# Performance work log

Hardware: AMD Instinct MI355X
Metric: run time of the kernel (lower is better)

Reference implementation:

```python
import math
import jax, jax.numpy as jnp
from jax import lax
import numpy as np


D_MODEL = 1024
BATCH = 8
SEQ = 4096
DEPTH = 2

GRID_W = 64
CTX_LEN = 256
N_MIXERS = 4
GROUP_WIDTH = D_MODEL // N_MIXERS
MIX_WIDTH = N_MIXERS * GROUP_WIDTH
Q_BLOCK = 128
CHUNK = 128
ROPE_THETA = 10000.0
NORM_EPS = 1e-6
FFN_RES = 0.5
D_FF = ((8 * D_MODEL // 3 + 127) // 128) * 128
N_MOD = 9

A_HEADS = 4
A_V_DIM = GROUP_WIDTH // A_HEADS
A_QK_DIM = A_V_DIM // 2
B_HEADS = 4
B_KV_HEADS = 2
B_HEAD_DIM = GROUP_WIDTH // B_HEADS
C_GROUPS = 4
C_GROUP_DIM = GROUP_WIDTH // C_GROUPS
D_HEADS = 4
D_V_DIM = GROUP_WIDTH // D_HEADS
D_NOPE_DIM = D_V_DIM
D_ROPE_DIM = D_V_DIM // 2
D_Q_RANK = D_MODEL // 4
D_KV_RANK = D_MODEL // 8

IN_SIZES = (A_HEADS * 2 * A_QK_DIM, A_HEADS * 2 * A_QK_DIM, A_HEADS * A_V_DIM,
            B_HEADS * B_HEAD_DIM, B_KV_HEADS * B_HEAD_DIM, B_KV_HEADS * B_HEAD_DIM,
            GROUP_WIDTH, GROUP_WIDTH,
            D_Q_RANK, D_KV_RANK, D_ROPE_DIM)
IN_WIDTH = (2 * A_HEADS * 2 * A_QK_DIM + A_HEADS * A_V_DIM + B_HEADS * B_HEAD_DIM
            + 2 * B_KV_HEADS * B_HEAD_DIM + 2 * GROUP_WIDTH + D_Q_RANK + D_KV_RANK + D_ROPE_DIM)


def rms_norm(x, g):
    xf = x.astype(jnp.float32)
    y = xf * lax.rsqrt(jnp.mean(xf * xf, axis=-1, keepdims=True) + NORM_EPS)
    return (y * g.astype(jnp.float32)).astype(x.dtype)


def layer_norm(x, g, b):
    xf = x.astype(jnp.float32)
    mu = jnp.mean(xf, axis=-1, keepdims=True)
    xc = xf - mu
    y = xc * lax.rsqrt(jnp.mean(xc * xc, axis=-1, keepdims=True) + NORM_EPS)
    return (y * g.astype(jnp.float32) + b.astype(jnp.float32)).astype(x.dtype)


def split_cols(p, sizes):
    idx = [int(i) for i in np.cumsum(sizes)[:-1]]
    return jnp.split(p, idx, axis=-1)


def swiglu(h, w1, w2):
    g, u = jnp.split(h @ w1, 2, axis=-1)
    return (jax.nn.silu(g) * u) @ w2


def lambda_init(layer_idx):
    return 0.8 - 0.6 * math.exp(-0.3 * layer_idx)


def axial_rope_tables(n_rows, rot_dim):
    rows = jnp.repeat(jnp.arange(n_rows, dtype=jnp.float32), GRID_W)
    cols = jnp.tile(jnp.arange(GRID_W, dtype=jnp.float32), n_rows)
    axis_dim = rot_dim // 2
    inv_freq = ROPE_THETA ** (-jnp.arange(0, axis_dim, 2, dtype=jnp.float32) / axis_dim)
    ang_r = rows[:, None] * inv_freq[None, :]
    ang_c = cols[:, None] * inv_freq[None, :]
    return (jnp.cos(ang_r), jnp.sin(ang_r), jnp.cos(ang_c), jnp.sin(ang_c))


def apply_rope_axis(x, cos, sin):
    half = x.shape[-1] // 2
    shp = (1, x.shape[1]) + (1,) * (x.ndim - 3) + (half,)
    cos = cos.reshape(shp)
    sin = sin.reshape(shp)
    xf = x.astype(jnp.float32)
    x1, x2 = xf[..., :half], xf[..., half:]
    return jnp.concatenate([x1 * cos - x2 * sin, x2 * cos + x1 * sin], axis=-1).astype(x.dtype)


def apply_rope_2d(x, tabs):
    cr, sr, cc, sc = tabs
    a = x.shape[-1] // 2
    return jnp.concatenate([apply_rope_axis(x[..., :a], cr, sr),
                            apply_rope_axis(x[..., a:], cc, sc)], axis=-1)


def sweep_query_blocks(fn, q):
    b, s = q.shape[:2]
    nb = s // Q_BLOCK
    qb = jnp.moveaxis(q.reshape((b, nb, Q_BLOCK) + q.shape[2:]), 1, 0)
    out = jnp.moveaxis(lax.map(fn, qb), 0, 1)
    return out.reshape((b, s) + out.shape[3:])


def diff_core(q, k, v, lam, scale):
    s = jnp.einsum('bqhmd,bkhmd->bhmqk', q, k).astype(jnp.float32) * scale
    p = jax.nn.softmax(s, axis=-1)
    w = p[:, :, 0] - lam * p[:, :, 1]
    return jnp.einsum('bhqk,bkhd->bqhd', w.astype(v.dtype), v)


def gqa_core(q, k, v, scale):
    s = jnp.einsum('bqhgd,bkhd->bhgqk', q, k).astype(jnp.float32) * scale
    p = jax.nn.softmax(s, axis=-1).astype(v.dtype)
    return jnp.einsum('bhgqk,bkhd->bqhgd', p, v)


def diff_attention_group(pc, pl, lam_vecs, g_subln, lam_init, rope, need_ctx):
    def heads(q, k, v):
        b, s = q.shape[:2]
        return (q.reshape(b, s, A_HEADS, 2, A_QK_DIM), k.reshape(b, s, A_HEADS, 2, A_QK_DIM),
                v.reshape(b, s, A_HEADS, A_V_DIM))
    qc, kc, vc = heads(*pc)
    ql, kl, vl = heads(*pl)
    ql = apply_rope_2d(ql, rope)
    kl = apply_rope_2d(kl, rope)
    lv = lam_vecs.astype(jnp.float32)
    lam = jnp.exp(jnp.sum(lv[0] * lv[1])) - jnp.exp(jnp.sum(lv[2] * lv[3])) + lam_init
    scale = A_QK_DIM ** -0.5
    k_all = jnp.concatenate([kc, kl], axis=1)
    v_all = jnp.concatenate([vc, vl], axis=1)
    o_lat = sweep_query_blocks(lambda qb: diff_core(qb, k_all, v_all, lam, scale), ql)

    def finish(o):
        b, s = o.shape[:2]
        return (rms_norm(o, g_subln) * (1.0 - lam_init)).reshape(b, s, A_HEADS * A_V_DIM)
    o_ctx = finish(diff_core(qc, kc, vc, lam, scale)) if need_ctx else None
    return o_ctx, finish(o_lat)


def gqa_group(pc, pl, g_qn, g_kn, rope, need_ctx):
    def heads(q, k, v):
        b, s = q.shape[:2]
        q = rms_norm(q.reshape(b, s, B_HEADS, B_HEAD_DIM), g_qn)
        k = rms_norm(k.reshape(b, s, B_KV_HEADS, B_HEAD_DIM), g_kn)
        return q, k, v.reshape(b, s, B_KV_HEADS, B_HEAD_DIM)
    qc, kc, vc = heads(*pc)
    ql, kl, vl = heads(*pl)
    ql = apply_rope_2d(ql, rope)
    kl = apply_rope_2d(kl, rope)
    n_rep = B_HEADS // B_KV_HEADS

    def group(q):
        return q.reshape(q.shape[:2] + (B_KV_HEADS, n_rep, B_HEAD_DIM))

    def flat(o):
        return o.reshape(o.shape[:2] + (B_HEADS * B_HEAD_DIM,))
    scale = B_HEAD_DIM ** -0.5
    k_all = jnp.concatenate([kc, kl], axis=1)
    v_all = jnp.concatenate([vc, vl], axis=1)
    o_lat = sweep_query_blocks(lambda qb: gqa_core(qb, k_all, v_all, scale), group(ql))
    o_ctx = flat(gqa_core(group(qc), kc, vc, scale)) if need_ctx else None
    return o_ctx, flat(o_lat)


def chunk_gmlp(u, v, w_sp, b_sp, ln_g, ln_b):
    u = jax.nn.gelu(u)
    v = layer_norm(jax.nn.gelu(v), ln_g, ln_b)
    b, s, _ = v.shape
    vr = v.reshape(b, s // CHUNK, CHUNK, C_GROUPS, C_GROUP_DIM)
    mixed = jnp.einsum('gpq,bnqgc->bnpgc', w_sp, vr) + b_sp.T[None, None, :, :, None]
    return u * mixed.reshape(b, s, C_GROUPS * C_GROUP_DIM)


def mla_group(pc, pl, g_qa, w_uq, g_kva, w_ukv, rope, need_ctx):
    def expand(cq, ckv, kr):
        b, s = cq.shape[:2]
        q = (rms_norm(cq, g_qa) @ w_uq).reshape(b, s, D_HEADS, D_NOPE_DIM + D_ROPE_DIM)
        kv = (rms_norm(ckv, g_kva) @ w_ukv).reshape(b, s, D_HEADS, D_NOPE_DIM + D_V_DIM)
        return (q[..., :D_NOPE_DIM], q[..., D_NOPE_DIM:], kv[..., :D_NOPE_DIM],
                kv[..., D_NOPE_DIM:], kr[:, :, None, :])

    def assemble(qn, qr, kn, kr):
        q = jnp.concatenate([qn, qr], axis=-1)[:, :, :, None, :]
        k = jnp.concatenate([kn, jnp.broadcast_to(kr, kn.shape[:3] + (D_ROPE_DIM,))], axis=-1)
        return q, k
    qn_c, qr_c, kn_c, v_c, kr_c = expand(*pc)
    qn_l, qr_l, kn_l, v_l, kr_l = expand(*pl)
    qr_l = apply_rope_2d(qr_l, rope)
    kr_l = apply_rope_2d(kr_l, rope)
    q_c, k_c = assemble(qn_c, qr_c, kn_c, kr_c)
    q_l, k_l = assemble(qn_l, qr_l, kn_l, kr_l)
    scale = (D_NOPE_DIM + D_ROPE_DIM) ** -0.5

    def flat(o):
        return o.reshape(o.shape[:2] + (D_HEADS * D_V_DIM,))
    k_all = jnp.concatenate([k_c, k_l], axis=1)
    v_all = jnp.concatenate([v_c, v_l], axis=1)
    o_lat = sweep_query_blocks(lambda qb: gqa_core(qb, k_all, v_all, scale), q_l)
    o_ctx = flat(gqa_core(q_c, k_c, v_c, scale)) if need_ctx else None
    return o_ctx, flat(o_lat)


def trunk_layer(x_ctx, x_lat, mod_ctx, mod_lat, params, ropes, lam_init, need_ctx):
    (g_pre, g_post, w_ffn1_in, w_ffn1_out, w_ffn2_in, w_ffn2_out, w_in, w_out,
     lam_vecs, g_subln, g_qnorm, g_knorm, w_spatial, b_spatial, ln_g, ln_b,
     g_q_a, w_uq, g_kv_a, w_ukv) = params
    rope_a, rope_b, rope_d = ropes

    def mod(m, i):
        return m[:, i, None, :]

    def pre(xs, m, j):
        return rms_norm(xs, g_pre[j]) * (1.0 + mod(m, 3 * j + 1)) + mod(m, 3 * j)

    def post(xs, y, m, j, w):
        return xs + w * mod(m, 3 * j + 2) * rms_norm(y, g_post[j])

    x_ctx = post(x_ctx, swiglu(pre(x_ctx, mod_ctx, 0), w_ffn1_in, w_ffn1_out), mod_ctx, 0, FFN_RES)
    x_lat = post(x_lat, swiglu(pre(x_lat, mod_lat, 0), w_ffn1_in, w_ffn1_out), mod_lat, 0, FFN_RES)

    pc = split_cols(pre(x_ctx, mod_ctx, 1) @ w_in, IN_SIZES)
    pl = split_cols(pre(x_lat, mod_lat, 1) @ w_in, IN_SIZES)
    a_c, a_l = diff_attention_group(pc[0:3], pl[0:3], lam_vecs, g_subln, lam_init, rope_a, need_ctx)
    b_c, b_l = gqa_group(pc[3:6], pl[3:6], g_qnorm, g_knorm, rope_b, need_ctx)
    c_l = chunk_gmlp(pl[6], pl[7], w_spatial, b_spatial, ln_g, ln_b)
    d_c, d_l = mla_group(pc[8:11], pl[8:11], g_q_a, w_uq, g_kv_a, w_ukv, rope_d, need_ctx)
    y_lat = jnp.concatenate([a_l, b_l, c_l, d_l], axis=-1) @ w_out
    x_lat = post(x_lat, y_lat, mod_lat, 1, 1.0)

    x_lat = post(x_lat, swiglu(pre(x_lat, mod_lat, 2), w_ffn2_in, w_ffn2_out), mod_lat, 2, FFN_RES)

    if need_ctx:
        c_c = chunk_gmlp(pc[6], pc[7], w_spatial, b_spatial, ln_g, ln_b)
        y_ctx = jnp.concatenate([a_c, b_c, c_c, d_c], axis=-1) @ w_out
        x_ctx = post(x_ctx, y_ctx, mod_ctx, 1, 1.0)
        x_ctx = post(x_ctx, swiglu(pre(x_ctx, mod_ctx, 2), w_ffn2_in, w_ffn2_out), mod_ctx, 2, FFN_RES)
    return x_ctx, x_lat


def setup_inputs(seed: int = 0) -> dict:
    key = jax.random.key(seed)
    ks = jax.random.split(key, 26)
    f32 = jnp.float32
    L = DEPTH

    def nrm(k, shape, s):
        return jax.random.normal(k, shape, f32) * s

    def gain(k, shape):
        return 1.0 + 0.05 * jax.random.normal(k, shape, f32)
    return {
# ... rest of the reference not shown
```

## Files before the change

### kernel.hip

```cpp
#include <hip/hip_runtime.h>
#include <hip/hip_cooperative_groups.h>
#include <stdint.h>
#include <cstdio>
namespace cg = cooperative_groups;

#ifndef MULTI_LAUNCH
#define MULTI_LAUNCH 0
#endif

typedef unsigned short bf16_t;
using bf16x8 = __attribute__((ext_vector_type(8))) short;
using f32x16 = __attribute__((ext_vector_type(16))) float;
using u32x4 = __attribute__((ext_vector_type(4))) unsigned;
using u32x2 = __attribute__((ext_vector_type(2))) unsigned;

#define DI __device__ __forceinline__
#define MFMA32(a, b, c) __builtin_amdgcn_mfma_f32_32x32x16_bf16((a), (b), (c), 0, 0, 0)

constexpr int NT = 4352;
constexpr int NB = 8;
constexpr int MROWS = NB * NT;
constexpr int DM = 1024;
constexpr int DFF = 2816;
constexpr int NIN = 2304;
constexpr int NTHREADS = 512;
constexpr float EPS = 1e-6f;
constexpr float LOG2E = 1.4426950408889634f;

constexpr size_t OFF_W1 = 0;
constexpr size_t OFF_W2 = 5767168;
constexpr size_t OFF_W3 = 8650752;
constexpr size_t OFF_W4 = 14417920;
constexpr size_t OFF_WIN = 17301504;
constexpr size_t OFF_WOUT = 19660800;
constexpr size_t OFF_WUQ = 20709376;
constexpr size_t OFF_WUKV = 20840448;
constexpr size_t OFF_WSP = 20905984;
constexpr size_t LAYER_W = 20971520;

constexpr size_t QA_OFF = 0;
constexpr size_t KA_OFF = 8912896;
constexpr size_t VAT_OFF = 17825792;
constexpr size_t QB_OFF = 26738688;
constexpr size_t KB_OFF = 35651584;
constexpr size_t VBT_OFF = 40108032;
constexpr size_t QD_OFF = 44564480;
constexpr size_t KD_OFF = 57933824;
constexpr size_t VDT_OFF = 71303168;

struct Params {
  const float *x, *c, *ctx, *c_ctx, *w_ada, *b_ada, *g_pre, *g_post, *w_ffn1_in, *w_ffn1_out, *w_ffn2_in,
      *w_ffn2_out, *w_in, *w_out, *lam_vecs, *g_subln, *g_qnorm, *g_knorm, *w_spatial, *b_spatial, *ln_g, *ln_b,
      *g_q_a, *w_uq, *g_kv_a, *w_ukv;
  float* out;
  bf16_t* wts;
  float* mods;
  float* rope;
  float* xctx;
  bf16_t* h;
  bf16_t* r1;
  bf16_t* r2;
  unsigned* bar;
  int phase_lo, phase_hi;
};

DI int otid() { int t = threadIdx.x; asm volatile("" : "+v"(t)); return t; }
DI float bf2f(bf16_t v) { return __uint_as_float(((unsigned)v) << 16); }
DI bf16_t f2bf(float f) { __bf16 b = (__bf16)f; return __builtin_bit_cast(unsigned short, b); }
DI unsigned pack2(float a, float b) {
  unsigned r;
  asm("v_cvt_pk_bf16_f32 %0, %1, %2" : "=v"(r) : "v"(a), "v"(b));
  return r;
}
DI float max3f(float a, float b, float c) {
  float r;
  asm("v_max3_f32 %0, %1, %2, %3" : "=v"(r) : "v"(a), "v"(b), "v"(c));
  return r;
}
DI int crow(int e, int hh) { return (e & 3) + 8 * (e >> 2) + 4 * hh; }
DI float wave_sum(float v) {
#pragma unroll
  for (int o = 32; o >= 1; o >>= 1) v += __shfl_xor(v, o);
  return v;
}
DI float gelu_tanh(float x) {
  float u = 0.7978845608028654f * (x + 0.044715f * x * x * x);
  float t = __builtin_amdgcn_exp2f(u * (2.f * LOG2E));
  float th = 1.f - 2.f * __builtin_amdgcn_rcpf(1.f + t);
  return 0.5f * x * (1.f + th);
}
DI float silu(float x) { return x * __builtin_amdgcn_rcpf(1.f + __builtin_amdgcn_exp2f(-x * LOG2E)); }

DI void convert_tile(const float* __restrict__ src, int K, int N, int mode, bf16_t* __restrict__ dst, int kt, int nt,
                     float* tile) {
  const int tid = otid();
  {
    const int kl = tid >> 6, n4 = (tid & 63) * 4;
    const int np = nt * 256 + n4;
    int sc = np;
    if (mode == 1) {
      int j = (np >> 7) & 1, tl = np >> 8, cc = np & 127;
      sc = j * DFF + tl * 128 + cc;
    }
    const bool valid = (mode == 1) || (np < N);
    float4 v[8];
#pragma unroll
    for (int i = 0; i < 8; ++i) {
      v[i] = make_float4(0.f, 0.f, 0.f, 0.f);
      if (valid) v[i] = *(const float4*)(src + (size_t)(kt * 64 + kl + 8 * i) * N + sc);
    }
#pragma unroll
    for (int i = 0; i < 8; ++i) {
      float* tp = tile + (kl + 8 * i) * 257 + n4;
      tp[0] = v[i].x; tp[1] = v[i].y; tp[2] = v[i].z; tp[3] = v[i].w;
    }
  }
  __syncthreads();
#pragma unroll
  for (int i = 0; i < 4; ++i) {
    const int cid = tid + i * NTHREADS;
    const int nl = cid >> 3, kc = (cid & 7) * 8;
    u32x4 o;
#pragma unroll
    for (int j = 0; j < 4; ++j) o[j] = pack2(tile[(kc + 2 * j) * 257 + nl], tile[(kc + 2 * j + 1) * 257 + nl]);
    *(u32x4*)(dst + (size_t)(nt * 256 + nl) * K + kt * 64 + kc) = o;
// ... 41 lines not shown
      float* red = (float*)(smem + 36864);
      for (int e = tid; e < 9 * 1024; e += NTHREADS) {
        int b = e >> 10, k = e & 1023;
        float v = (b < 8) ? p.c[b * 1024 + k] : p.c_ctx[k];
        s[e] = silu(v);
      }
      __syncthreads();
      const int w = tid >> 6, lane = tid & 63;
      const int col = cg64 * 64 + lane;
      float acc[9];
#pragma unroll
      for (int b = 0; b < 9; ++b) acc[b] = 0.f;
      const float* wp = p.w_ada + (size_t)l * 1024 * 9216 + col;
      for (int k = w * 128; k < w * 128 + 128; ++k) {
        float wv = wp[(size_t)k * 9216];
#pragma unroll
        for (int b = 0; b < 9; ++b) acc[b] += s[b * 1024 + k] * wv;
      }
#pragma unroll
      for (int b = 0; b < 9; ++b) red[(w * 9 + b) * 64 + lane] = acc[b];
      __syncthreads();
      for (int e = tid; e < 9 * 64; e += NTHREADS) {
        int b = e >> 6, ln = e & 63;
        float t = 0.f;
#pragma unroll
        for (int ww = 0; ww < 8; ++ww) t += red[(ww * 9 + b) * 64 + ln];
        int cc = cg64 * 64 + ln;
        p.mods[((size_t)l * 9 + b) * 9216 + cc] = t + p.b_ada[(size_t)l * 9216 + cc];
      }
      __syncthreads();
    } else {
      for (int e = tid; e < 64 * 8; e += NTHREADS) {
        int pos = e >> 3, j = e & 7;
        float inv = __builtin_amdgcn_exp2f(-(float)j * (13.287712379549449f / 8.f));
        float rev = (float)pos * inv * 0.15915494309189535f;
        p.rope[e] = __builtin_amdgcn_cosf(rev);
        p.rope[512 + e] = __builtin_amdgcn_sinf(rev);
      }
      for (int e = tid; e < 64 * 16; e += NTHREADS) {
        int pos = e >> 4, j = e & 15;
        float inv = __builtin_amdgcn_exp2f(-(float)j * (13.287712379549449f / 16.f));
        float rev = (float)pos * inv * 0.15915494309189535f;
        p.rope[1024 + e] = __builtin_amdgcn_cosf(rev);
        p.rope[2048 + e] = __builtin_amdgcn_sinf(rev);
      }
    }
  }
}

DI void phase_rowpass(const Params& p, int bid, int nblk, int l_post, int j_post, float wres, int l_pre,
                              int j_pre, bool src_inputs, bool lat_only) {
  const int tid = otid(); const int lane = tid & 63, w = tid >> 6;
  const int gw = bid * 8 + w, nw = nblk * 8;
  const int nrows = lat_only ? NB * 4096 : MROWS;
  const int rpw = (nrows + nw - 1) / nw;
  const int r_begin = gw * rpw, r_end = (r_begin + rpw < nrows) ? r_begin + rpw : nrows;
  const bf16_t* __restrict__ y = p.r2;
  const bool has_post = j_post >= 0, has_pre = j_pre >= 0;
  float4 gate[4], gpo[4], shf[4], scl[4], gpr[4];
  int cur_mrow = -1;
  const float* __restrict__ gpost_p = p.g_post + ((size_t)l_post * 3 + (has_post ? j_post : 0)) * DM;
  const float* __restrict__ gpre_p = p.g_pre + ((size_t)(has_pre ? l_pre : 0) * 3 + (has_pre ? j_pre : 0)) * DM;
#pragma unroll
  for (int c = 0; c < 4; ++c) {
    gpo[c] = has_post ? *(const float4*)(gpost_p + c * 256 + lane * 4) : make_float4(0.f, 0.f, 0.f, 0.f);
    gpr[c] = has_pre ? *(const float4*)(gpre_p + c * 256 + lane * 4) : make_float4(0.f, 0.f, 0.f, 0.f);
    gate[c] = shf[c] = scl[c] = make_float4(0.f, 0.f, 0.f, 0.f);
  }
  float4 xn[4];
  u32x2 yn[4];
#define RP_ROW(ri, R, bb, tt)                                              \
  const int R = lat_only ? (((ri) >> 12) * NT + 256 + ((ri) & 4095)) : (ri); \
  const int bb = R / NT, tt = R - bb * NT;
#define RP_SRC(bb, tt, ptr)                                                                       \
  const float* ptr;                                                                               \
  if ((tt) < 256) ptr = (src_inputs ? p.ctx : p.xctx) + ((size_t)(bb) * 256 + (tt)) * DM;        \
  else ptr = (src_inputs ? p.x : p.out) + ((size_t)(bb) * 4096 + ((tt) - 256)) * DM;
  if (r_begin < r_end) {
    RP_ROW(r_begin, R0, b0, t0)
    RP_SRC(b0, t0, s0)
#pragma unroll
    for (int c = 0; c < 4; ++c) {
      xn[c] = *(const float4*)(s0 + c * 256 + lane * 4);
      if (has_post) yn[c] = *(const u32x2*)(y + (size_t)R0 * DM + c * 256 + lane * 4);
    }
  }
  for (int ri = r_begin; ri < r_end; ++ri) {
    RP_ROW(ri, R, b, t)
    const bool isctx = t < 256;
    const int mrow = isctx ? 8 : b;
    float* dst = isctx ? p.xctx + ((size_t)b * 256 + t) * DM : p.out + ((size_t)b * 4096 + (t - 256)) * DM;
    float xv[16], yv[16];
#pragma unroll
    for (int c = 0; c < 4; ++c) {
      xv[c * 4 + 0] = xn[c].x; xv[c * 4 + 1] = xn[c].y; xv[c * 4 + 2] = xn[c].z; xv[c * 4 + 3] = xn[c].w;
      yv[c * 4 + 0] = __uint_as_float(yn[c][0] << 16);
      yv[c * 4 + 1] = __uint_as_float(yn[c][0] & 0xffff0000u);
      yv[c * 4 + 2] = __uint_as_float(yn[c][1] << 16);
      yv[c * 4 + 3] = __uint_as_float(yn[c][1] & 0xffff0000u);
    }
    if (ri + 1 < r_end) {
      RP_ROW(ri + 1, Rn, bn, tn)
      RP_SRC(bn, tn, sn)
#pragma unroll
      for (int c = 0; c < 4; ++c) {
        xn[c] = *(const float4*)(sn + c * 256 + lane * 4);
        if (has_post) yn[c] = *(const u32x2*)(y + (size_t)Rn * DM + c * 256 + lane * 4);
      }
    }
    if (mrow != cur_mrow) {
      cur_mrow = mrow;
      const float* mpo = p.mods + ((size_t)l_post * 9 + mrow) * 9216 + (3 * (has_post ? j_post : 0) + 2) * DM;
      const float* mpr = p.mods + ((size_t)(has_pre ? l_pre : 0) * 9 + mrow) * 9216 + (3 * (has_pre ? j_pre : 0)) * DM;
#pragma unroll
      for (int c = 0; c < 4; ++c) {
        if (has_post) gate[c] = *(const float4*)(mpo + c * 256 + lane * 4);
        if (has_pre) {
          shf[c] = *(const float4*)(mpr + c * 256 + lane * 4);
          scl[c] = *(const float4*)(mpr + DM + c * 256 + lane * 4);
        }
      }
    }
    if (has_post) {
      float ss = 0.f;
#pragma unroll
      for (int q = 0; q < 16; ++q) ss += yv[q] * yv[q];
      ss = wave_sum(ss);
      const float rstd = rsqrtf(ss * (1.f / DM) + EPS) * wres;
#pragma unroll
      for (int c = 0; c < 4; ++c) {
        xv[c * 4 + 0] += gate[c].x * yv[c * 4 + 0] * rstd * gpo[c].x;
        xv[c * 4 + 1] += gate[c].y * yv[c * 4 + 1] * rstd * gpo[c].y;
        xv[c * 4 + 2] += gate[c].z * yv[c * 4 + 2] * rstd * gpo[c].z;
        xv[c * 4 + 3] += gate[c].w * yv[c * 4 + 3] * rstd * gpo[c].w;
        *(float4*)(dst + c * 256 + lane * 4) = make_float4(xv[c * 4 + 0], xv[c * 4 + 1], xv[c * 4 + 2], xv[c * 4 + 3]);
      }
    }
    if (has_pre) {
      float ss = 0.f;
#pragma unroll
      for (int q = 0; q < 16; ++q) ss += xv[q] * xv[q];
      ss = wave_sum(ss);
      const float rstd = rsqrtf(ss * (1.f / DM) + EPS);
#pragma unroll
      for (int c = 0; c < 4; ++c) {
        float h0 = xv[c * 4 + 0] * rstd * gpr[c].x * (1.f + scl[c].x) + shf[c].x;
        float h1 = xv[c * 4 + 1] * rstd * gpr[c].y * (1.f + scl[c].y) + shf[c].y;
        float h2 = xv[c * 4 + 2] * rstd * gpr[c].z * (1.f + scl[c].z) + shf[c].z;
        float h3 = xv[c * 4 + 3] * rstd * gpr[c].w * (1.f + scl[c].w) + shf[c].w;
        u32x2 o;
        o[0] = pack2(h0, h1);
        o[1] = pack2(h2, h3);
        *(u32x2*)(p.h + (size_t)R * DM + c * 256 + lane * 4) = o;
      }
    }
  }
#undef RP_ROW
#undef RP_SRC
}

enum { EPI_SWIGLU = 0, EPI_Y = 1, EPI_WIN = 2, EPI_UQ = 3, EPI_UKV = 4 };

DI void gemm_mainloop(const bf16_t* __restrict__ A, int lda, const bf16_t* __restrict__ Bt, int ldb, int K, char* smem,
                      f32x16 (&acc)[4][2]) {
  const int tid = otid(), lane = tid & 63, w = tid >> 6, wm = w >> 2, wn = w & 3, r = lane & 31, hh = lane >> 5;
  const int lc = tid & 7, lr = tid >> 3;
  const bf16_t* ap = A + (size_t)lr * lda + lc * 8;
  const bf16_t* bp = Bt + (size_t)lr * ldb + lc * 8;
  const int st_off = lr * 128 + ((lc ^ ((lr >> 1) & 7)) << 4);
  u32x4 ra[4], rb[4];
#pragma unroll
  for (int i = 0; i < 4; ++i)
#pragma unroll
    for (int j = 0; j < 2; ++j)
#pragma unroll
      for (int e = 0; e < 16; ++e) acc[i][j][e] = 0.f;
  const int nk = K >> 6;
#pragma unroll
  for (int i = 0; i < 4; ++i) {
    ra[i] = *(const u32x4*)(ap + (size_t)i * 64 * lda);
    rb[i] = *(const u32x4*)(bp + (size_t)i * 64 * ldb);
  }
#pragma unroll
  for (int i = 0; i < 4; ++i) {
    *(u32x4*)(smem + st_off + i * 8192) = ra[i];
    *(u32x4*)(smem + 32768 + st_off + i * 8192) = rb[i];
  }
  __syncthreads();
  const int sw = (r >> 1) & 7;
#pragma unroll 1
  for (int kt = 0; kt < nk; ++kt) {
    char* cur = smem + (kt & 1) * 65536;
    const bool more = (kt + 1 < nk);
    if (more) {
      ap += 64;
      bp += 64;
#pragma unroll
      for (int i = 0; i < 4; ++i) {
        ra[i] = *(const u32x4*)(ap + (size_t)i * 64 * lda);
        rb[i] = *(const u32x4*)(bp + (size_t)i * 64 * ldb);
      }
    }
    const char* abase = cur + (wm * 128 + r) * 128;
    const char* bbase = cur + 32768 + (wn * 64 + r) * 128;
#pragma unroll
    for (int ks = 0; ks < 4; ++ks) {
      const int off = (((2 * ks + hh) ^ sw) << 4);
      bf16x8 af[4], bfr[2];
#pragma unroll
      for (int i = 0; i < 4; ++i) af[i] = *(const bf16x8*)(abase + i * 4096 + off);
#pragma unroll
      for (int j = 0; j < 2; ++j) bfr[j] = *(const bf16x8*)(bbase + j * 4096 + off);
#pragma unroll
      for (int i = 0; i < 4; ++i)
// ... 178 lines not shown
#pragma unroll
    for (int b = 0; b < 2; ++b)
#pragma unroll
      for (int m = 0; m < 4; ++m)
#pragma unroll
        for (int n = 0; n < 2; ++n) acc[a][b][m][n] = (f32x4){0.f, 0.f, 0.f, 0.f};
  bf16x8 At[4][2], B0[2][2], B1[2][2];
  const int nt = K >> 6;
  G8_WAIT_V(0);
  G8_STAGE(G8_SB(0, 0), Bt, gb0, gb1, ldb, 0, 0);
  G8_STAGE(G8_SA(0, 0), A, ga0, ga1, lda, 0, 0);
  G8_STAGE(G8_SB(0, 1), Bt, gb0, gb1, ldb, 128, 0);
  G8_STAGE(G8_SA(0, 1), A, ga0, ga1, lda, 128, 0);
  if (wr == 1) G8_BAR;
  G8_WAIT_V(4); G8_BAR;
  G8_STAGE(G8_SB(1, 0), Bt, gb0, gb1, ldb, 0, 1);
  G8_STAGE(G8_SA(1, 0), A, ga0, ga1, lda, 0, 1);
  G8_STAGE(G8_SB(1, 1), Bt, gb0, gb1, ldb, 128, 1);
  G8_WAIT_V(6); G8_BAR;
#pragma unroll 1
  for (int t = 0; t < nt - 2; t += 2) {
    G8_LDB(B0, 0, 0); G8_SCHED; G8_LDA(At, 0, 0); G8_STAGE(G8_SA(1, 1), A, ga0, ga1, lda, 128, t + 1);
    G8_WAIT_L(8); G8_BAR; G8_WAIT_L(0); G8_MMA(0, 0, At, B0); G8_BAR; G8_SCHED;
    G8_LDB(B1, 0, 1); G8_STAGE(G8_SB(0, 0), Bt, gb0, gb1, ldb, 0, t + 2);
    G8_BAR; G8_WAIT_L(0); G8_MMA(0, 1, At, B1); G8_BAR;
    G8_LDA(At, 0, 1); G8_STAGE(G8_SA(0, 0), A, ga0, ga1, lda, 0, t + 2);
    G8_BAR; G8_WAIT_L(0); G8_MMA(1, 0, At, B0); G8_BAR; G8_SCHED;
    G8_STAGE(G8_SB(0, 1), Bt, gb0, gb1, ldb, 128, t + 2);
    G8_WAIT_V(6); G8_BAR; G8_MMA(1, 1, At, B1); G8_BAR;
    G8_LDB(B0, 1, 0); G8_SCHED; G8_LDA(At, 1, 0); G8_STAGE(G8_SA(0, 1), A, ga0, ga1, lda, 128, t + 2);
    G8_WAIT_L(8); G8_BAR; G8_WAIT_L(0); G8_MMA(0, 0, At, B0); G8_BAR; G8_SCHED;
    G8_LDB(B1, 1, 1); G8_STAGE(G8_SB(1, 0), Bt, gb0, gb1, ldb, 0, t + 3);
    G8_BAR; G8_WAIT_L(0); G8_MMA(0, 1, At, B1); G8_BAR;
    G8_LDA(At, 1, 1); G8_STAGE(G8_SA(1, 0), A, ga0, ga1, lda, 0, t + 3);
    G8_BAR; G8_WAIT_L(0); G8_MMA(1, 0, At, B0); G8_BAR; G8_SCHED;
    G8_STAGE(G8_SB(1, 1), Bt, gb0, gb1, ldb, 128, t + 3);
    G8_WAIT_V(6); G8_BAR; G8_MMA(1, 1, At, B1); G8_BAR;
  }
  {
    G8_LDB(B0, 0, 0); G8_LDA(At, 0, 0); G8_STAGE(G8_SA(1, 1), A, ga0, ga1, lda, 128, nt - 1);
    G8_BAR; G8_WAIT_L(0); G8_MMA(0, 0, At, B0); G8_BAR;
    G8_LDB(B1, 0, 1); G8_BAR; G8_WAIT_L(0); G8_MMA(0, 1, At, B1); G8_BAR;
    G8_LDA(At, 0, 1); G8_WAIT_V(4); G8_BAR; G8_WAIT_L(0); G8_MMA(1, 0, At, B0); G8_MMA(1, 1, At, B1); G8_BAR;
  }
  {
    G8_LDB(B0, 1, 0); G8_LDA(At, 1, 0); G8_WAIT_V(2); G8_BAR; G8_WAIT_L(0); G8_MMA(0, 0, At, B0); G8_BAR;
    G8_LDB(B1, 1, 1); G8_WAIT_V(0); G8_BAR; G8_WAIT_L(0); G8_MMA(0, 1, At, B1); G8_BAR;
    G8_LDA(At, 1, 1); G8_BAR; G8_WAIT_L(0); G8_MMA(1, 0, At, B0); G8_MMA(1, 1, At, B1); G8_BAR;
  }
  if (wr == 0) G8_BAR;
}

DI void gemm8_tile(const Params& p, char* smem_g, int mode, const bf16_t* A, int lda, const bf16_t* Bt, int K, int rt,
                   int ct) {
  f32x4 acc[2][2][4][2];
  const int row0 = rt * 256, col0 = ct * 256;
  gemm8_mainloop(A + (size_t)row0 * lda, lda, Bt + (size_t)col0 * K, K, K,
                 (__attribute__((address_space(3))) char*)smem_g, acc);
  const int tid = otid();
  const int wid = tid >> 6, lane = tid & 63, wr = wid >> 2, wc = wid & 3, fr = lane & 15, fq = lane >> 4;
  const int b = row0 / NT;
  const int rw = row0 + wr * 64 + fq * 4;
  if (mode == EPI_SWIGLU) {
    bf16_t* act = p.r1;
#pragma unroll
    for (int ai = 0; ai < 2; ++ai)
#pragma unroll
      for (int m = 0; m < 4; ++m)
#pragma unroll
        for (int n = 0; n < 2; ++n)
#pragma unroll
          for (int j = 0; j < 4; ++j) {
            float g = acc[ai][0][m][n][j], u = acc[ai][1][m][n][j];
            act[(size_t)(rw + ai * 128 + m * 16 + j) * DFF + ct * 128 + wc * 32 + n * 16 + fr] = f2bf(silu(g) * u);
          }
  } else if (mode == EPI_Y) {
    bf16_t* y = p.r2;
#pragma unroll
    for (int ai = 0; ai < 2; ++ai)
#pragma unroll
      for (int bj = 0; bj < 2; ++bj)
#pragma unroll
        for (int m = 0; m < 4; ++m)
#pragma unroll
          for (int n = 0; n < 2; ++n)
#pragma unroll
            for (int j = 0; j < 4; ++j)
              y[(size_t)(rw + ai * 128 + m * 16 + j) * DM + col0 + bj * 128 + wc * 32 + n * 16 + fr] =
                  f2bf(acc[ai][bj][m][n][j]);
  } else {
    const int tw16 = row0 - b * NT + wr * 64 + (((fq & 1) << 1) | (fq >> 1)) * 4;
#pragma unroll
    for (int bj = 0; bj < 2; ++bj) {
      const int cb = col0 + bj * 128 + wc * 32;
      const bool isAv = (cb >= 512 && cb < 768);
      const bool isBv = (cb >= 1152 && cb < 1280);
      if (isAv || isBv) {
        bf16_t* vt;
        if (isAv) vt = p.r2 + VAT_OFF + (size_t)((b * 4 + (cb - 512) / 64) * 64 + (cb & 32)) * NT;
        else vt = p.r2 + VBT_OFF + (size_t)((b * 2 + (cb - 1152) / 64) * 64 + (cb & 32)) * NT;
#pragma unroll
        for (int ai = 0; ai < 2; ++ai)
#pragma unroll
          for (int m = 0; m < 4; ++m)
#pragma unroll
            for (int n = 0; n < 2; ++n) {
              u32x2 o;
              o[0] = pack2(acc[ai][bj][m][n][0], acc[ai][bj][m][n][1]);
              o[1] = pack2(acc[ai][bj][m][n][2], acc[ai][bj][m][n][3]);
              *(u32x2*)(vt + (size_t)(n * 16 + fr) * NT + tw16 + ai * 128 + m * 16) = o;
            }
      } else {
        bf16_t* pp = p.r1;
#pragma unroll
        for (int ai = 0; ai < 2; ++ai)
#pragma unroll
          for (int m = 0; m < 4; ++m)
#pragma unroll
            for (int n = 0; n < 2; ++n)
#pragma unroll
              for (int j = 0; j < 4; ++j)
                pp[(size_t)(rw + ai * 128 + m * 16 + j) * NIN + cb + n * 16 + fr] = f2bf(acc[ai][bj][m][n][j]);
      }
    }
  }
}

DI int xcd_vb(int bid, int nblk) {
  if (nblk & 7) return bid;
  return (bid & 7) * (nblk >> 3) + (bid >> 3);
}

DI void phase_gemm(const Params& p, char* smem, int bid, int nblk, int mode, int layer, const bf16_t* A, int lda,
                           const bf16_t* Bt, int K, int nct, bool lat_only) {
  const int nrt = lat_only ? 128 : 136;
  const int total = nrt * nct;
  const int nig = 8 * nct;
  for (int t = xcd_vb(bid, nblk); t < total; t += nblk) {
    const int gid = t / nig, fm = gid * 8;
    const int gsz = (nrt - fm) < 8 ? (nrt - fm) : 8;
    const int rem = t - gid * nig;
    int rti = fm + rem % gsz, ct = rem / gsz;
    int rt = lat_only ? lat_tile(rti) : rti;
    gemm8_tile(p, smem, mode, A, lda, Bt, K, rt, ct);
  }
}

DI void phase_rowprep(const Params& p, int bid, int nblk, int l) {
  const int tid = otid(); const int lane = tid & 63, w = tid >> 6;
  const int gw = bid * 8 + w, nw = nblk * 8;
  const float* __restrict__ ropeAc = p.rope;
  const float* __restrict__ ropeAs = p.rope + 512;
  const float* __restrict__ ropeBc = p.rope + 1024;
  const float* __restrict__ ropeBs = p.rope + 2048;
  const float gqn = p.g_qnorm[l * 64 + lane], gkn = p.g_knorm[l * 64 + lane];
  float lng[4], lnb[4], gqa[4], gkva[2];
#pragma unroll
  for (int i = 0; i < 4; ++i) {
    lng[i] = p.ln_g[l * 256 + i * 64 + lane];
    lnb[i] = p.ln_b[l * 256 + i * 64 + lane];
    gqa[i] = p.g_q_a[l * 256 + i * 64 + lane];
  }
  gkva[0] = p.g_kv_a[l * 128 + lane];
  gkva[1] = p.g_kv_a[l * 128 + 64 + lane];
  const float scaleA = 0.17677669529663687f * LOG2E;
  const float scaleB = 0.125f * LOG2E;
  bf16_t* __restrict__ qkv = p.r2;
  const int rpw = (MROWS + nw - 1) / nw;
  const int r_begin = gw * rpw, r_end = (r_begin + rpw < MROWS) ? r_begin + rpw : MROWS;
  float na[8], nb_[6], nc[8], nd[6], nkr = 0.f;
#define RPREP_LOAD(Rr)                                                                   \
  do {                                                                                   \
    const bf16_t* _P = p.r1 + (size_t)(Rr) * NIN;                                        \
    _Pragma("unroll") for (int i = 0; i < 8; ++i) na[i] = bf2f(_P[i * 64 + lane]);       \
    _Pragma("unroll") for (int i = 0; i < 6; ++i) nb_[i] = bf2f(_P[768 + i * 64 + lane]); \
    _Pragma("unroll") for (int i = 0; i < 8; ++i) nc[i] = bf2f(_P[1280 + i * 64 + lane]); \
    _Pragma("unroll") for (int i = 0; i < 6; ++i) nd[i] = bf2f(_P[1792 + i * 64 + lane]); \
    nkr = bf2f(_P[2176 + (lane & 31)]);                                                  \
  } while (0)
  if (r_begin < r_end) RPREP_LOAD(r_begin);
  for (int R = r_begin; R < r_end; ++R) {
    const int b = R / NT, t = R - b * NT;
    const bool isctx = t < 256;
    const int pos = t - 256;
    const int prow = pos >> 6, pcol = pos & 63;
    bf16_t* P = p.r1 + (size_t)R * NIN;
    float va[8], vb[6], vc[8], vd[6], vkr;
#pragma unroll
    for (int i = 0; i < 8; ++i) { va[i] = na[i]; vc[i] = nc[i]; }
#pragma unroll
    for (int i = 0; i < 6; ++i) { vb[i] = nb_[i]; vd[i] = nd[i]; }
    vkr = nkr;
    if (R + 1 < r_end) RPREP_LOAD(R + 1);
    {
      const int d = lane & 31;
      const int pa = (d & 16) ? pcol : prow;
      float cs = 1.f, sn = 0.f;
// ... 199 lines not shown
#define ATT_ISSUE(tile, stoff)                                                                                    \
  do {                                                                                                            \
    const int _tl = (tile) < nt ? (tile) : nt - 1;                                                                \
    lchar* _st = smem + (stoff);                                                                                  \
    _Pragma("unroll") for (int u = 0; u < GK; ++u) __builtin_amdgcn_global_load_lds(                              \
        (const unsigned*)(ksrc[u] + (size_t)_tl * 64 * DQK), (lds_u32*)(_st + kslot[u]), 16, 0, 0);                \
    __builtin_amdgcn_global_load_lds((const unsigned*)(vsrc + _tl * 64), (lds_u32*)(_st + vslot), 16, 0, 0);      \
  } while (0)
#define ATT_WAITG()                                                    \
  do {                                                                 \
    if (GK == 1) asm volatile("s_waitcnt vmcnt(2)" ::: "memory");      \
    else asm volatile("s_waitcnt vmcnt(3)" ::: "memory");              \
  } while (0)

  f32x16 O[NMAP][2];
  float mrun[NMAP], lrun[NMAP];
#pragma unroll
  for (int m = 0; m < NMAP; ++m) {
    mrun[m] = 0.f;
    lrun[m] = 0.f;
#pragma unroll
    for (int d = 0; d < 2; ++d)
#pragma unroll
      for (int e = 0; e < 16; ++e) O[m][d][e] = 0.f;
  }
  const int kq = (r >> 2) & 3, k8 = (r >> 1) & 7;
  const int koff = r * (CPR * 16), voff = r * 128;

#define ATT_QK(Sx, so, m, base)                                                                          \
  do {                                                                                                   \
    _Pragma("unroll") for (int t2 = 0; t2 < 2; ++t2) {                                                   \
      _Pragma("unroll") for (int e = 0; e < 16; ++e) Sx[t2][e] = -(base);                                \
      _Pragma("unroll") for (int kk = 0; kk < KK; ++kk) {                                                \
        const int c = kk * 2 + hh;                                                                       \
        const int cp = (CPR == 8) ? (c ^ k8) : ((c & 12) | ((c & 3) ^ kq));                              \
        bf16x8 a = *(const bf16x8*)(smem + (so) + (m) * KMAPB + t2 * 32 * (CPR * 16) + koff + cp * 16);  \
        Sx[t2] = MFMA32(a, qf[m][kk], Sx[t2]);                                                           \
      }                                                                                                  \
    }                                                                                                    \
  } while (0)
#define ATT_PV(Px, so, m)                                                                                \
  do {                                                                                                   \
    _Pragma("unroll") for (int d = 0; d < 2; ++d) _Pragma("unroll") for (int t2 = 0; t2 < 2; ++t2)       \
        _Pragma("unroll") for (int s2 = 0; s2 < 2; ++s2) {                                               \
      const int c = t2 * 4 + s2 * 2 + hh;                                                                \
      bf16x8 vf = *(const bf16x8*)(smem + (so) + KBYTES + d * 32 * 128 + voff + ((c ^ k8) * 16));        \
      O[m][d] = MFMA32(vf, Px[t2][s2], O[m][d]);                                                         \
    }                                                                                                    \
  } while (0)
#define ATT_SOFTMAX(Sx, sbase, Px, m, first)                                                             \
  do {                                                                                                   \
    float mx = fmaxf(Sx[0][0], Sx[1][0]);                                                                \
    _Pragma("unroll") for (int e = 1; e < 16; ++e) mx = max3f(mx, Sx[0][e], Sx[1][e]);                   \
    mx = fmaxf(mx, __shfl_xor(mx, 32));                                                                  \
    const float drift = mrun[m] - (sbase);                                                               \
    const float mxr = mx - drift;                                                                        \
    const bool up = (first) || (mxr > THR);                                                              \
    if (__builtin_amdgcn_ballot_w64(up || (drift != 0.f)) != 0ull) {                                     \
      const float sh = up ? mxr : 0.f;                                                                   \
      const float alpha = (first) ? 1.f : __builtin_amdgcn_exp2f(-sh);                                   \
      mrun[m] += sh;                                                                                     \
      lrun[m] *= alpha;                                                                                  \
      _Pragma("unroll") for (int d = 0; d < 2; ++d) _Pragma("unroll") for (int e = 0; e < 16; ++e)       \
          O[m][d][e] *= alpha;                                                                           \
      const float tot = drift + sh;                                                                      \
      _Pragma("unroll") for (int t2 = 0; t2 < 2; ++t2) _Pragma("unroll") for (int e = 0; e < 16; ++e)    \
          Sx[t2][e] -= tot;                                                                              \
    }                                                                                                    \
    float sum = 0.f;                                                                                     \
    _Pragma("unroll") for (int t2 = 0; t2 < 2; ++t2) _Pragma("unroll") for (int e = 0; e < 16; ++e) {    \
      float pv = __builtin_amdgcn_exp2f(Sx[t2][e]);                                                      \
      Sx[t2][e] = pv;                                                                                    \
      sum += pv;                                                                                         \
    }                                                                                                    \
    lrun[m] += sum;                                                                                      \
    _Pragma("unroll") for (int t2 = 0; t2 < 2; ++t2) _Pragma("unroll") for (int s2 = 0; s2 < 2; ++s2) {  \
      u32x4 pk;                                                                                          \
      _Pragma("unroll") for (int j = 0; j < 4; ++j)                                                      \
          pk[j] = pack2(Sx[t2][8 * s2 + 2 * j], Sx[t2][8 * s2 + 2 * j + 1]);                             \
      Px[t2][s2] = __builtin_bit_cast(bf16x8, pk);                                                       \
    }                                                                                                    \
  } while (0)

  f32x16 Sa[2], Sb[2];
  bf16x8 Pa[2][2], Pb[2][2];
  float basea = 0.f, baseb = 0.f;
#pragma unroll
  for (int t2 = 0; t2 < 2; ++t2)
#pragma unroll
    for (int s2 = 0; s2 < 2; ++s2) {
      u32x4 z = {0u, 0u, 0u, 0u};
      Pa[t2][s2] = __builtin_bit_cast(bf16x8, z);
      Pb[t2][s2] = __builtin_bit_cast(bf16x8, z);
    }
  ATT_ISSUE(0, 0);
  ATT_ISSUE(1, STAGE);
  ATT_ISSUE(2, 2 * STAGE);
  if (GK == 1) asm volatile("s_waitcnt vmcnt(4)" ::: "memory");
  else asm volatile("s_waitcnt vmcnt(6)" ::: "memory");
  __builtin_amdgcn_s_barrier();
  asm volatile("" ::: "memory");
  ATT_QK(Sa, 0, 0, 0.f);
  int sp = 0, sc = 0, sn = STAGE, si = 3 * STAGE;
#define ATT_ADV()                                         \
  do {                                                    \
    sp = sc; sc = sn;                                     \
    sn = (sn + STAGE == NS * STAGE) ? 0 : sn + STAGE;     \
// ... 149 lines not shown
    for (int d = 0; d < 2; ++d)
#pragma unroll
      for (int e = 0; e < 16; ++e) O[g][d][e] = 0.f;
  }
  ATT_ISSUE(0);
  ATT_ISSUE(1);
  ATT_ISSUE(2);
  const int kq = (r >> 2) & 3, k8 = (r >> 1) & 7;
#pragma unroll 1
  for (int it = 0; it < nt; ++it) {
    if (GK == 1) asm volatile("s_waitcnt vmcnt(4)" ::: "memory");
    else asm volatile("s_waitcnt vmcnt(6)" ::: "memory");
    __builtin_amdgcn_s_barrier();
    asm volatile("" ::: "memory");
    ATT_ISSUE(it + 3);
    const lchar* cur = smem + (it & (NS - 1)) * STAGE;
    f32x16 S[2][2];
    {
      constexpr int KSTEP = (KK > 4) ? 3 : KK;
      const unsigned kbase = (unsigned)(size_t)cur + r * (CPR * 16);
#pragma unroll
      for (int g = 0; g < 2; ++g)
#pragma unroll
        for (int t2 = 0; t2 < 2; ++t2)
#pragma unroll
          for (int e = 0; e < 16; ++e) S[g][t2][e] = -mrun[g];
#pragma unroll
      for (int kb = 0; kb < KK; kb += KSTEP) {
        bf16x8 kf[2 * KSTEP];
#pragma unroll
        for (int k2 = 0; k2 < KSTEP; ++k2) {
          const int c = (kb + k2) * 2 + hh;
          const int cp = (CPR == 8) ? (c ^ k8) : ((c & 12) | ((c & 3) ^ kq));
          const unsigned ad = kbase + cp * 16;
          asm volatile("ds_read_b128 %0, %1" : "=v"(kf[2 * k2]) : "v"(ad));
          asm volatile("ds_read_b128 %0, %1 offset:%2" : "=v"(kf[2 * k2 + 1]) : "v"(ad), "n"(32 * CPR * 16));
        }
#pragma unroll
        for (int k2 = 0; k2 < KSTEP; ++k2)
#pragma unroll
          for (int t2 = 0; t2 < 2; ++t2) {
            asm volatile("s_waitcnt lgkmcnt(%1)" : "+v"(kf[2 * k2 + t2]) : "n"(2 * KSTEP - 1 - (2 * k2 + t2)));
#pragma unroll
            for (int g = 0; g < 2; ++g) S[g][t2] = MFMA32(kf[2 * k2 + t2], qf[g][kb + k2], S[g][t2]);
          }
      }
    }
    bf16x8 pb[2][2][2];
#pragma unroll
    for (int g = 0; g < 2; ++g) {
      float mx = fmaxf(S[g][0][0], S[g][1][0]);
#pragma unroll
      for (int e = 1; e < 16; ++e) mx = max3f(mx, S[g][0][e], S[g][1][e]);
      mx = fmaxf(mx, __shfl_xor(mx, 32));
      const bool need = (it == 0) || (mx > THR);
      if (__builtin_amdgcn_ballot_w64(need) != 0ull) {
        const float sh = need ? mx : 0.f;
        const float alpha = (it == 0) ? 1.f : __builtin_amdgcn_exp2f(-sh);
        mrun[g] += sh;
        lrun[g] *= alpha;
#pragma unroll
        for (int d = 0; d < 2; ++d)
#pragma unroll
          for (int e = 0; e < 16; ++e) O[g][d][e] *= alpha;
#pragma unroll
        for (int t2 = 0; t2 < 2; ++t2)
#pragma unroll
          for (int e = 0; e < 16; ++e) S[g][t2][e] -= sh;
      }
      float sum = 0.f;
#pragma unroll
      for (int t2 = 0; t2 < 2; ++t2)
#pragma unroll
        for (int e = 0; e < 16; ++e) {
          float pv = __builtin_amdgcn_exp2f(S[g][t2][e]);
          S[g][t2][e] = pv;
          sum += pv;
        }
      lrun[g] += sum;
#pragma unroll
      for (int t2 = 0; t2 < 2; ++t2)
#pragma unroll
        for (int s2 = 0; s2 < 2; ++s2) {
          u32x4 pk;
#pragma unroll
          for (int j = 0; j < 4; ++j) pk[j] = pack2(S[g][t2][8 * s2 + 2 * j], S[g][t2][8 * s2 + 2 * j + 1]);
          pb[g][t2][s2] = __builtin_bit_cast(bf16x8, pk);
        }
    }
    {
      bf16x8 vf[8];
      const unsigned vbase = (unsigned)(size_t)cur + KBYTES + r * 128;
#pragma unroll
      for (int q = 0; q < 4; ++q) {
        const unsigned ad = vbase + (((q * 2 + hh) ^ k8) * 16);
        asm volatile("ds_read_b128 %0, %1" : "=v"(vf[2 * q]) : "v"(ad));
        asm volatile("ds_read_b128 %0, %1 offset:4096" : "=v"(vf[2 * q + 1]) : "v"(ad));
      }
#pragma unroll
      for (int q = 0; q < 4; ++q)
#pragma unroll
        for (int d = 0; d < 2; ++d) {
          asm volatile("s_waitcnt lgkmcnt(%1)" : "+v"(vf[2 * q + d]) : "n"(7 - (2 * q + d)));
#pragma unroll
          for (int g = 0; g < 2; ++g) O[g][d] = MFMA32(vf[2 * q + d], pb[g][q >> 1][q & 1], O[g][d]);
        }
    }
// ... 232 lines not shown
```

Before: 5.343 ms.

## Split-K context-row output GEMM tiles and reduce partials in rowpass

The output GEMM (EPI_Y) now handles the context row tiles with split-K work items instead of full-K tiles. Each split writes fp32 partials to a scratch area past r2, and the row pass sums them. The row pass now gives every wave an even share of latent rows plus context rows, so the sparse context tiles do not cause load imbalance or a long tail. Separately, the cross-half max reduction in the attention softmax uses permlane32_swap instead of a shuffle. The risk is extra fp32 scratch traffic, plus a reliance on the scratch buffer past r2 being large enough.

```diff
diff --git a/kernel.hip b/kernel.hip
--- a/kernel.hip
+++ b/kernel.hip
@@ -71,6 +71,11 @@
   unsigned r;
   asm("v_cvt_pk_bf16_f32 %0, %1, %2" : "=v"(r) : "v"(a), "v"(b));
   return r;
+}
+DI float xhalf_max(float x) {
+  const unsigned u = __float_as_uint(x);
+  auto r = __builtin_amdgcn_permlane32_swap(u, u, false, false);
+  return fmaxf(__uint_as_float(r[0]), __uint_as_float(r[1]));
 }
 DI float max3f(float a, float b, float c) {
   float r;
@@ -218,9 +223,10 @@
                               int j_pre, bool src_inputs, bool lat_only) {
   const int tid = otid(); const int lane = tid & 63, w = tid >> 6;
   const int gw = bid * 8 + w, nw = nblk * 8;
-  const int nrows = lat_only ? NB * 4096 : MROWS;
-  const int rpw = (nrows + nw - 1) / nw;
-  const int r_begin = gw * rpw, r_end = (r_begin + rpw < nrows) ? r_begin + rpw : nrows;
+  const int nlat_pw = (NB * 4096 + nw - 1) / nw;
+  const int nctx_pw = lat_only ? 0 : (NB * 256 + nw - 1) / nw;
+  const int r_begin = 0, r_end = nlat_pw + nctx_pw;
+  const int nsplit = (j_post == 1) ? 4 : 7;
   const bf16_t* __restrict__ y = p.r2;
   const bool has_post = j_post >= 0, has_pre = j_pre >= 0;
   float4 gate[4], gpo[4], shf[4], scl[4], gpr[4];
@@ -235,8 +241,12 @@
   }
   float4 xn[4];
   u32x2 yn[4];
-#define RP_ROW(ri, R, bb, tt)                                              \
-  const int R = lat_only ? (((ri) >> 12) * NT + 256 + ((ri) & 4095)) : (ri); \
+#define RP_ROW(ri, R, bb, tt)                                                                      \
+  int R;                                                                                           \
+  if ((ri) < nlat_pw) { int _li = gw * nlat_pw + (ri); if (_li > NB * 4096 - 1) _li = NB * 4096 - 1; \
+    R = (_li >> 12) * NT + 256 + (_li & 4095); }                                                   \
+  else { int _ci = gw * nctx_pw + ((ri) - nlat_pw); if (_ci > NB * 256 - 1) _ci = NB * 256 - 1;     \
+    R = (_ci >> 8) * NT + (_ci & 255); }                                                           \
   const int bb = R / NT, tt = R - bb * NT;
 #define RP_SRC(bb, tt, ptr)                                                                       \
   const float* ptr;                                                                               \
@@ -248,7 +258,7 @@
 #pragma unroll
     for (int c = 0; c < 4; ++c) {
       xn[c] = *(const float4*)(s0 + c * 256 + lane * 4);
-      if (has_post) yn[c] = *(const u32x2*)(y + (size_t)R0 * DM + c * 256 + lane * 4);
+      if (has_post && t0 >= 256) yn[c] = *(const u32x2*)(y + (size_t)R0 * DM + c * 256 + lane * 4);
     }
   }
   for (int ri = r_begin; ri < r_end; ++ri) {
@@ -265,15 +275,32 @@
       yv[c * 4 + 2] = __uint_as_float(yn[c][1] << 16);
       yv[c * 4 + 3] = __uint_as_float(yn[c][1] & 0xffff0000u);
     }
+    if (isctx && has_post) {
+      const float* pp = (const float*)((const char*)p.r2 + (size_t)MROWS * DM * 2) + ((size_t)b * 256 + t) * DM + lane * 4;
+      float4 q4[7][4];
+#pragma unroll
+      for (int sp = 0; sp < 7; ++sp)
+#pragma unroll
+        for (int c = 0; c < 4; ++c)
+          q4[sp][c] = (sp < nsplit) ? *(const float4*)(pp + (size_t)sp * 2048 * DM + c * 256) : make_float4(0.f, 0.f, 0.f, 0.f);
+#pragma unroll
+      for (int c = 0; c < 4; ++c) {
+        float4 a4 = q4[0][c];
+#pragma unroll
+        for (int sp = 1; sp < 7; ++sp) { a4.x += q4[sp][c].x; a4.y += q4[sp][c].y; a4.z += q4[sp][c].z; a4.w += q4[sp][c].w; }
+        yv[c * 4 + 0] = a4.x; yv[c * 4 + 1] = a4.y; yv[c * 4 + 2] = a4.z; yv[c * 4 + 3] = a4.w;
+      }
+    }
     if (ri + 1 < r_end) {
       RP_ROW(ri + 1, Rn, bn, tn)
       RP_SRC(bn, tn, sn)
 #pragma unroll
       for (int c = 0; c < 4; ++c) {
         xn[c] = *(const float4*)(sn + c * 256 + lane * 4);
-        if (has_post) yn[c] = *(const u32x2*)(y + (size_t)Rn * DM + c * 256 + lane * 4);
-      }
-    }
+        if (has_post && tn >= 256) yn[c] = *(const u32x2*)(y + (size_t)Rn * DM + c * 256 + lane * 4);
+      }
+    }
+    if (!((ri < nlat_pw) ? (gw * nlat_pw + ri < NB * 4096) : (gw * nctx_pw + (ri - nlat_pw) < NB * 256))) continue;
     if (mrow != cur_mrow) {
       cur_mrow = mrow;
       const float* mpo = p.mods + ((size_t)l_post * 9 + mrow) * 9216 + (3 * (has_post ? j_post : 0) + 2) * DM;
@@ -325,7 +352,7 @@
 #undef RP_SRC
 }
 
-enum { EPI_SWIGLU = 0, EPI_Y = 1, EPI_WIN = 2, EPI_UQ = 3, EPI_UKV = 4 };
+enum { EPI_SWIGLU = 0, EPI_Y = 1, EPI_WIN = 2, EPI_UQ = 3, EPI_UKV = 4, EPI_YCTX = 5 };
 
 DI void gemm_mainloop(const bf16_t* __restrict__ A, int lda, const bf16_t* __restrict__ Bt, int ldb, int K, char* smem,
                       f32x16 (&acc)[4][2]) {
@@ -610,10 +637,10 @@
 }
 
 DI void gemm8_tile(const Params& p, char* smem_g, int mode, const bf16_t* A, int lda, const bf16_t* Bt, int K, int rt,
-                   int ct) {
+                   int ct, int k0 = 0, int klen = 0, int split = 0) {
   f32x4 acc[2][2][4][2];
   const int row0 = rt * 256, col0 = ct * 256;
-  gemm8_mainloop(A + (size_t)row0 * lda, lda, Bt + (size_t)col0 * K, K, K,
+  gemm8_mainloop(A + (size_t)row0 * lda + k0, lda, Bt + (size_t)col0 * K + k0, K, klen ? klen : K,
                  (__attribute__((address_space(3))) char*)smem_g, acc);
   const int tid = otid();
   const int wid = tid >> 6, lane = tid & 63, wr = wid >> 2, wc = wid & 3, fr = lane & 15, fq = lane >> 4;
@@ -632,6 +659,21 @@
             float g = acc[ai][0][m][n][j], u = acc[ai][1][m][n][j];
             act[(size_t)(rw + ai * 128 + m * 16 + j) * DFF + ct * 128 + wc * 32 + n * 16 + fr] = f2bf(silu(g) * u);
           }
+  } else if (mode == EPI_YCTX) {
+    float* yc = (float*)((char*)p.r2 + (size_t)MROWS * DM * 2) + (size_t)split * 2048 * DM + (size_t)(b * 256) * DM;
+    const int tl = wr * 64 + fq * 4;
+#pragma unroll
+    for (int ai = 0; ai < 2; ++ai)
+#pragma unroll
+      for (int bj = 0; bj < 2; ++bj)
+#pragma unroll
+        for (int m = 0; m < 4; ++m)
+#pragma unroll
+          for (int n = 0; n < 2; ++n)
+#pragma unroll
+            for (int j = 0; j < 4; ++j)
+              yc[(size_t)(tl + ai * 128 + m * 16 + j) * DM + col0 + bj * 128 + wc * 32 + n * 16 + fr] =
+                  acc[ai][bj][m][n][j];
   } else if (mode == EPI_Y) {
     bf16_t* y = p.r2;
 #pragma unroll
@@ -691,16 +733,30 @@
 
 DI void phase_gemm(const Params& p, char* smem, int bid, int nblk, int mode, int layer, const bf16_t* A, int lda,
                            const bf16_t* Bt, int K, int nct, bool lat_only) {
-  const int nrt = lat_only ? 128 : 136;
-  const int total = nrt * nct;
+  const bool ctx_split = (mode == EPI_Y) && !lat_only;
+  const bool lat = lat_only || ctx_split;
+  const int nrt = lat ? 128 : 136;
+  const int nfull = nrt * nct;
+  const int nsplit = (K == DFF) ? 7 : 4;
+  const int total = nfull + (ctx_split ? 32 * nsplit : 0);
   const int nig = 8 * nct;
   for (int t = xcd_vb(bid, nblk); t < total; t += nblk) {
-    const int gid = t / nig, fm = gid * 8;
-    const int gsz = (nrt - fm) < 8 ? (nrt - fm) : 8;
-    const int rem = t - gid * nig;
-    int rti = fm + rem % gsz, ct = rem / gsz;
-    int rt = lat_only ? lat_tile(rti) : rti;
-    gemm8_tile(p, smem, mode, A, lda, Bt, K, rt, ct);
+    if (t < nfull) {
+      const int gid = t / nig, fm = gid * 8;
+      const int gsz = (nrt - fm) < 8 ? (nrt - fm) : 8;
+      const int rem = t - gid * nig;
+      int rti = fm + rem % gsz, ct = rem / gsz;
+      int rt = lat ? lat_tile(rti) : rti;
+      gemm8_tile(p, smem, mode, A, lda, Bt, K, rt, ct);
+    } else {
+      const int u = t - nfull;
+      const int tile = u / nsplit, sp = u - tile * nsplit;
+      const int rt = (tile >> 2) * 17, ct = tile & 3;
+      int k0, klen;
+      if (K == DFF) { k0 = sp * 384; klen = (sp == 6) ? 512 : 384; }
+      else { klen = K / 4; k0 = sp * klen; }
+      gemm8_tile(p, smem, EPI_YCTX, A, lda, Bt, K, rt, ct, k0, klen, sp);
+    }
   }
 }
 
@@ -1006,7 +1062,7 @@
   do {                                                                                                   \
     float mx = fmaxf(Sx[0][0], Sx[1][0]);                                                                \
     _Pragma("unroll") for (int e = 1; e < 16; ++e) mx = max3f(mx, Sx[0][e], Sx[1][e]);                   \
-    mx = fmaxf(mx, __shfl_xor(mx, 32));                                                                  \
+    mx = xhalf_max(mx);                                                                  \
     const float drift = mrun[m] - (sbase);                                                               \
     const float mxr = mx - drift;                                                                        \
     const bool up = (first) || (mxr > THR);                                                              \
@@ -1262,7 +1318,7 @@
       float mx = fmaxf(S[g][0][0], S[g][1][0]);
 #pragma unroll
       for (int e = 1; e < 16; ++e) mx = max3f(mx, S[g][0][e], S[g][1][e]);
-      mx = fmaxf(mx, __shfl_xor(mx, 32));
+      mx = xhalf_max(mx);
       const bool need = (it == 0) || (mx > THR);
       if (__builtin_amdgcn_ballot_w64(need) != 0ull) {
         const float sh = need ? mx : 0.f;
```

After: 5.323 ms, median of 2. About the same (-0.4%).
